# Kernel optimization log

Measured on AMD Instinct MI355X. Metric: run time of the kernel, lower is better.

Reference implementation:

```python
"""Hybrid autoregressive decoder trunk with parallel head groups.

Each of DEPTH layers: h = RMSNorm(x); one combined input projection of h whose
columns are partitioned among three head groups (multi-head latent attention with
decoupled rotary key, differential attention with ALiBi, RWKV-7 time mixing) plus
a SiLU gate path of the full mixing width. Each group output is multiplied by its
slice of SiLU(gate); the groups are concatenated, mapped by one output projection
and added to the residual stream. A final RMSNorm closes the trunk.

Inputs:  x (BATCH, SEQ, D_MODEL) float32, positions (SEQ,) int32, per-layer
         weights stacked on a leading DEPTH axis (RWKV value-residual weights on a
         leading DEPTH-1 axis, used by layers 1..DEPTH-1).
Output:  (BATCH, SEQ, D_MODEL).
"""
import math
import jax, jax.numpy as jnp
from jax import lax
import numpy as np

D_MODEL = 1024
BATCH = 16
SEQ = 2048
DEPTH = 2

F32 = jnp.float32
D_MIX = D_MODEL
NORM_EPS = 1e-6
Q_BLOCK = 128
MLA_HEADS = 6
MLA_NOPE = 64
MLA_ROPE = 32
MLA_V = 64
MLA_Q_RANK = 256
MLA_KV_RANK = 128
ROPE_THETA = 10000.0
MLA_W = MLA_HEADS * MLA_V
DIFF_HEADS = 4
DIFF_DH = 32
DIFF_W = DIFF_HEADS * 2 * DIFF_DH
DIFF_SUBLN_EPS = 1e-5
RW_HEADS = 6
RW_N = 64
RW_W = RW_HEADS * RW_N
RW_DECAY_RANK = 64
RW_AAA_RANK = 64
RW_MV_RANK = 32
RW_GN_EPS = 64e-5
RW_SHIFT_BASE = 3 * RW_W + RW_DECAY_RANK + RW_AAA_RANK
C_BASE = MLA_Q_RANK + MLA_KV_RANK + MLA_ROPE + 3 * DIFF_W + D_MIX + RW_SHIFT_BASE


def _split(t, sizes):
    return jnp.split(t, np.cumsum(sizes).tolist(), axis=-1)


def _rmsnorm(x, g, eps=NORM_EPS):
    xf = x.astype(F32)
    y = xf * lax.rsqrt(jnp.mean(xf * xf, axis=-1, keepdims=True) + eps) * g.astype(F32)
    return y.astype(x.dtype)


def _rope(t, positions):
    half = t.shape[-1] // 2
    inv = ROPE_THETA ** (-jnp.arange(half, dtype=F32) / half)
    ang = positions.astype(F32)[:, None] * inv[None, :]
    cos = jnp.cos(ang)[None, :, None, :]
    sin = jnp.sin(ang)[None, :, None, :]
    t = t.astype(F32)
    t1, t2 = t[..., :half], t[..., half:]
    return jnp.concatenate([t1 * cos - t2 * sin, t1 * sin + t2 * cos], axis=-1)


def _causal_mask(q0, kend):
    q_idx = q0 + jnp.arange(Q_BLOCK)
    k_idx = jnp.arange(kend)
    return k_idx[None, :] <= q_idx[:, None]


def _alibi_slopes(n):
    return 2.0 ** (-8.0 * jnp.arange(1, n + 1, dtype=F32) / n)


def _mla_branch(cq, ckv, kpe, positions, g_q, g_kv, w_uq, w_ukv):
    B, S, _ = cq.shape
    dt = cq.dtype
    q = (_rmsnorm(cq, g_q) @ w_uq).reshape(B, S, MLA_HEADS, MLA_NOPE + MLA_ROPE)
    kv = (_rmsnorm(ckv, g_kv) @ w_ukv).reshape(B, S, MLA_HEADS, MLA_NOPE + MLA_V)
    q_nope, q_pe = q[..., :MLA_NOPE], q[..., MLA_NOPE:]
    k_nope, v = kv[..., :MLA_NOPE], kv[..., MLA_NOPE:]
    q_pe = _rope(q_pe, positions)
    k_pe = jnp.broadcast_to(_rope(kpe[:, :, None, :], positions), (B, S, MLA_HEADS, MLA_ROPE))
    q = jnp.concatenate([q_nope.astype(F32), q_pe], axis=-1).transpose(0, 2, 1, 3)
    k = jnp.concatenate([k_nope.astype(F32), k_pe], axis=-1).transpose(0, 2, 1, 3)
    v = v.astype(F32).transpose(0, 2, 1, 3)
    scale = (MLA_NOPE + MLA_ROPE) ** -0.5
    outs = []
    for q0 in range(0, S, Q_BLOCK):
        kend = q0 + Q_BLOCK
        s = jnp.einsum('bhqd,bhkd->bhqk', q[:, :, q0:kend], k[:, :, :kend]) * scale
        s = jnp.where(_causal_mask(q0, kend), s, -jnp.inf)
        p = jax.nn.softmax(s, axis=-1)
        outs.append(jnp.einsum('bhqk,bhkd->bhqd', p, v[:, :, :kend]))
    o = jnp.concatenate(outs, axis=2)
    return o.transpose(0, 2, 1, 3).reshape(B, S, MLA_W).astype(dt)


def _diff_branch(q, k, v, positions, lam, g_sub, layer):
    B, S, _ = q.shape
    dt = q.dtype
    q = q.astype(F32).reshape(B, S, DIFF_HEADS, 2, DIFF_DH).transpose(0, 2, 3, 1, 4)
    k = k.astype(F32).reshape(B, S, DIFF_HEADS, 2, DIFF_DH).transpose(0, 2, 3, 1, 4)
    v = v.astype(F32).reshape(B, S, DIFF_HEADS, 2 * DIFF_DH).transpose(0, 2, 1, 3)
    lam = lam.astype(F32)
    lam_init = 0.8 - 0.6 * math.exp(-0.3 * (layer + 1))
    lam_full = jnp.exp(jnp.sum(lam[0] * lam[1])) - jnp.exp(jnp.sum(lam[2] * lam[3])) + lam_init
    slopes = _alibi_slopes(DIFF_HEADS)[None, :, None, None, None]
    pos = positions.astype(F32)
    scale = DIFF_DH ** -0.5
    outs = []
    for q0 in range(0, S, Q_BLOCK):
        kend = q0 + Q_BLOCK
        s = jnp.einsum('bhmqd,bhmkd->bhmqk', q[:, :, :, q0:kend], k[:, :, :, :kend]) * scale
        dist = jnp.abs(pos[q0:kend, None] - pos[None, :kend])
        s = s - slopes * dist
        s = jnp.where(_causal_mask(q0, kend), s, -jnp.inf)
        p = jax.nn.softmax(s, axis=-1)
        a = p[:, :, 0] - lam_full * p[:, :, 1]
        outs.append(jnp.einsum('bhqk,bhkd->bhqd', a, v[:, :, :kend]))
    o = jnp.concatenate(outs, axis=2)
    o = _rmsnorm(o, g_sub, DIFF_SUBLN_EPS) * (1.0 - lam_init)
    return o.transpose(0, 2, 1, 3).reshape(B, S, DIFF_W).astype(dt)


def _wkv7_scan(r, w, k, v, a, b):
    B, S, H, N = r.shape

    def step(state, inp):
        r_t, w_t, k_t, v_t, a_t, b_t = inp
        sa = jnp.einsum('bhvk,bhk->bhv', state, a_t)
        state = (state * w_t[:, :, None, :] + sa[..., None] * b_t[:, :, None, :]
                 + v_t[..., None] * k_t[:, :, None, :])
        return state, jnp.einsum('bhvk,bhk->bhv', state, r_t)

    xs = tuple(jnp.moveaxis(t, 1, 0) for t in (r, w, k, v, a, b))
    _, ys = lax.scan(step, jnp.zeros((B, H, N, N), F32), xs)
    return jnp.moveaxis(ys, 0, 1)


def _rwkv7_branch(p, mu, w0, w2, a0, a2, k_k, k_a, r_k, ln_w, ln_b, v_first, v0, v2):
    B, S, _ = p.shape
    dt = p.dtype
    p = p.astype(F32)
    prev = jnp.pad(p, ((0, 0), (1, 0), (0, 0)))[:, :S]
    xs = p + (prev - p) * mu.astype(F32)
    r, k, v, hw, ha, hv = _split(xs, [RW_W, RW_W, RW_W, RW_DECAY_RANK, RW_AAA_RANK])
    w = -jax.nn.softplus(-(w0 + jnp.tanh(hw) @ w2)) - 0.5
    a = jax.nn.sigmoid(a0 + ha @ a2)
    if v_first is None:
        v_first = v
    else:
        v = v + (v_first - v) * jax.nn.sigmoid(v0 + hv @ v2)
    heads = lambda t: t.reshape(B, S, RW_HEADS, RW_N)
    kk = heads(k * k_k)
    kk = kk / jnp.maximum(jnp.sqrt(jnp.sum(kk * kk, axis=-1, keepdims=True)), 1e-12)
    k = k * (1.0 + (a - 1.0) * k_a)
    r, k, v, a = heads(r), heads(k), heads(v), heads(a)
    decay = jnp.exp(-jnp.exp(heads(w)))
    y = _wkv7_scan(r, decay, k, v, -kk, kk * a)
    mean = jnp.mean(y, axis=-1, keepdims=True)
    var = jnp.mean(jnp.square(y - mean), axis=-1, keepdims=True)
    y = ((y - mean) * lax.rsqrt(var + RW_GN_EPS) * ln_w.reshape(RW_HEADS, RW_N)
         + ln_b.reshape(RW_HEADS, RW_N))
    y = y + jnp.sum(r * k * r_k, axis=-1, keepdims=True) * v
    return y.reshape(B, S, RW_W).astype(dt), v_first


def setup_inputs(seed: int = 0) -> dict:
    key = jax.random.key(seed)
    ks = iter(jax.random.split(key, 32))
    normal = lambda shape, scale: jax.random.normal(next(ks), shape, F32) * scale
    gain = lambda shape: 1.0 + normal(shape, 0.02)
    uniform = lambda shape, lo, hi: jax.random.uniform(next(ks), shape, F32, lo, hi)
    L, Lv = DEPTH, DEPTH - 1
    x = normal((BATCH, SEQ, D_MODEL), 1.0)
    offset = jax.random.randint(next(ks), (), 0, 4096, dtype=jnp.int32)
    positions = offset + jnp.arange(SEQ, dtype=jnp.int32)
    return {
        'x': x,
        'positions': positions,
        'pre_g': gain((L, D_MODEL)),
        'w_in': normal((L, D_MODEL, C_BASE), D_MODEL ** -0.5),
        'w_in_vres': normal((Lv, D_MODEL, RW_MV_RANK), D_MODEL ** -0.5),
        'w_out': normal((L, D_MIX, D_MODEL), D_MIX ** -0.5),
        'mla_gq': gain((L, MLA_Q_RANK)),
        'mla_gkv': gain((L, MLA_KV_RANK)),
        'mla_wuq': normal((L, MLA_Q_RANK, MLA_HEADS * (MLA_NOPE + MLA_ROPE)), MLA_Q_RANK ** -0.5),
        'mla_wukv': normal((L, MLA_KV_RANK, MLA_HEADS * (MLA_NOPE + MLA_V)), MLA_KV_RANK ** -0.5),
        'diff_lam': normal((L, 4, DIFF_DH), 0.1),
        'diff_gsub': gain((L, 2 * DIFF_DH)),
        'rw_mu': uniform((L, RW_SHIFT_BASE), 0.0, 1.0),
        'rw_mu_vres': uniform((Lv, RW_MV_RANK), 0.0, 1.0),
        'rw_w0': uniform((L, RW_W), -6.0, -1.0),
        'rw_w2': normal((L, RW_DECAY_RANK, RW_W), RW_DECAY_RANK ** -0.5),
        'rw_a0': normal((L, RW_W), 0.1),
        'rw_a2': normal((L, RW_AAA_RANK, RW_W), RW_AAA_RANK ** -0.5),
        'rw_v0': 1.0 + normal((Lv, RW_W), 0.1),
        'rw_v2': normal((Lv, RW_MV_RANK, RW_W), RW_MV_RANK ** -0.5),
        'rw_kk': 0.85 + normal((L, RW_W), 0.02),
        'rw_ka': gain((L, RW_W)),
        'rw_rk': normal((L, RW_HEADS, RW_N), 0.1),
        'rw_lnw': gain((L, RW_W)),
        'rw_lnb': normal((L, RW_W), 0.02),
        'final_g': gain((D_MODEL,)),
    }


def reference(x, positions, pre_g, w_in, w_in_vres, w_out, mla_gq, mla_gkv, mla_wuq, mla_wukv,
              diff_lam, diff_gsub, rw_mu, rw_mu_vres, rw_w0, rw_w2, rw_a0, rw_a2, rw_v0, rw_v2,
              rw_kk, rw_ka, rw_rk, rw_lnw, rw_lnb, final_g):
    v_first = None
    for layer in range(DEPTH):
        h = _rmsnorm(x, pre_g[layer])
        if layer == 0:
            w_comb, mu = w_in[0], rw_mu[0]
            v0, v2 = None, None
        else:
            w_comb = jnp.concatenate([w_in[layer], w_in_vres[layer - 1]], axis=1)
            mu = jnp.concatenate([rw_mu[layer], rw_mu_vres[layer - 1]], axis=0)
            v0, v2 = rw_v0[layer - 1], rw_v2[layer - 1]
        proj = h @ w_comb
        cq, ckv, kpe, dq, dk, dv, gate, rw = _split(
            proj, [MLA_Q_RANK, MLA_KV_RANK, MLA_ROPE, DIFF_W, DIFF_W, DIFF_W, D_MIX])
        o_mla = _mla_branch(cq, ckv, kpe, positions, mla_gq[layer], mla_gkv[layer],
                            mla_wuq[layer], mla_wukv[layer])
        o_diff = _diff_branch(dq, dk, dv, positions, diff_lam[layer], diff_gsub[layer], layer)
        o_rw, v_first = _rwkv7_branch(rw, mu, rw_w0[layer], rw_w2[layer], rw_a0[layer], rw_a2[layer],
                                      rw_kk[layer], rw_ka[layer], rw_rk[layer], rw_lnw[layer],
                                      rw_lnb[layer], v_first, v0, v2)
        g_mla, g_diff, g_rw = _split(gate, [MLA_W, DIFF_W])
        mixed = jnp.concatenate([o_mla * jax.nn.silu(g_mla), o_diff * jax.nn.silu(g_diff),
                                 o_rw * jax.nn.silu(g_rw)], axis=-1)
        x = x + mixed @ w_out[layer]
    return _rmsnorm(x, final_g)
```

## Files before the change

### kernel.hip

```cpp
#include <hip/hip_runtime.h>
#include <hip/hip_cooperative_groups.h>
#include <cstdio>
#include <cstdint>
namespace cg = cooperative_groups;

#ifndef PROBE
#define PROBE 0
#endif
#ifndef MK_LAUNCHES
#define MK_LAUNCHES 1
#endif

typedef unsigned short bf16_t;
typedef short bf16x8 __attribute__((ext_vector_type(8)));
typedef float f32x4 __attribute__((ext_vector_type(4)));
#define DI __device__ __forceinline__

constexpr int NB = 16, SEQ = 2048, T = NB * SEQ, DM = 1024;
constexpr int NP = 3584;
constexpr int LDPA = 1536;
constexpr int LDPB = 1728;
constexpr int NPHASE = 9;
constexpr int LDS_BYTES = 73728 + 1024 + 1024;
constexpr int NTH = 256;
// ... 6 lines not shown
constexpr size_t SZ_WO = (size_t)1024 * 1024 * 2;
constexpr size_t OFF_WO = OFF_WC + 2 * SZ_WC;
constexpr size_t SZ_WUQ = (size_t)640 * 256 * 2;
constexpr size_t OFF_WUQ = OFF_WO + 2 * SZ_WO;
constexpr size_t SZ_WUKV = (size_t)768 * 128 * 2;
constexpr size_t OFF_WUKV = OFF_WUQ + 2 * SZ_WUQ;
constexpr size_t SZ_L = (size_t)384 * 64 * 2;
constexpr size_t OFF_W2 = OFF_WUKV + 2 * SZ_WUKV;
constexpr size_t OFF_A2 = OFF_W2 + 2 * SZ_L;
constexpr size_t OFF_V2 = OFF_A2 + 2 * SZ_L;
constexpr size_t OFF_R1 = OFF_V2 + SZ_L;
constexpr size_t SZ_QK = (size_t)T * 576 * 2;
constexpr size_t OFF_PA = OFF_R1 + 2 * SZ_QK;
constexpr size_t OFF_R2 = OFF_PA + (size_t)T * LDPA * 2;
constexpr size_t OFF_VTM = OFF_R2 + (size_t)T * LDPB * 2;
constexpr size_t OFF_VTD = OFF_VTM + (size_t)T * 384 * 2;
constexpr size_t SZ_SC = (size_t)T * 384 * 2;
constexpr size_t OFF_SC = OFF_VTD + (size_t)T * 256 * 2;
constexpr size_t OFF_LA = OFF_SC + 6 * SZ_SC;
constexpr size_t OFF_CU = OFF_LA + (size_t)T * 192 * 2;
constexpr size_t WS_END = OFF_CU + 3 * 4096 * 4;
static_assert(OFF_R1 % 256 == 0, "align");

struct KP { const float* in[26]; float* out; unsigned char* ws; int ph_lo, ph_hi; };

DI unsigned f2bf(float f) { unsigned u = __float_as_uint(f); return (u + 0x7fffu + ((u >> 16) & 1u)) >> 16; }
DI float bf2f(bf16_t h) { return __uint_as_float(((unsigned)h) << 16); }
typedef __bf16 bf2v_t __attribute__((ext_vector_type(2)));
typedef float f2v_t __attribute__((ext_vector_type(2)));
DI unsigned pk2(float a, float b) { f2v_t f = {a, b}; return __builtin_bit_cast(unsigned, __builtin_convertvector(f, bf2v_t)); }
DI void store4bf(bf16_t* p, f32x4 v) { uint2 u; u.x = pk2(v[0], v[1]); u.y = pk2(v[2], v[3]); *(uint2*)p = u; }
DI f32x4 up4(uint2 u) { f32x4 r; r[0] = __uint_as_float(u.x << 16); r[1] = __uint_as_float(u.x & 0xffff0000u); r[2] = __uint_as_float(u.y << 16); r[3] = __uint_as_float(u.y & 0xffff0000u); return r; }
DI f32x4 load4bf(const bf16_t* p) { return up4(*(const uint2*)p); }
DI float wave_sum(float v) {
#pragma unroll
  for (int o = 1; o < 64; o <<= 1) v += __shfl_xor(v, o);
  return v;
}
DI float ex2(float x) { return __builtin_amdgcn_exp2f(x); }
DI float fexp(float x) { return __builtin_amdgcn_exp2f(x * 1.4426950408889634f); }
DI float sigm(float x) { return 1.f / (1.f + fexp(-x)); }
DI float silu(float x) { return x / (1.f + fexp(-x)); }
template <int CTRL> DI float dppmov(float x) { return __builtin_bit_cast(float, __builtin_amdgcn_update_dpp(0, __builtin_bit_cast(int, x), CTRL, 0xF, 0xF, true)); }
DI float rowsum16(float x) {
  x += dppmov<0xB1>(x);
  x += dppmov<0x4E>(x);
  x += dppmov<0x124>(x);
  x += dppmov<0x128>(x);
  return x;
}
DI int otid() { int t = threadIdx.x; asm volatile("" : "+v"(t)); return t; }
#define MFMA16(a, b, c) __builtin_amdgcn_mfma_f32_16x16x32_bf16((a), (b), (c), 0, 0, 0)

template <int MI, class Epi>
DI void gemm_tile(unsigned char* lds, const bf16_t* __restrict__ A, int lda, const bf16_t* __restrict__ Bt, int ldb, int K, int row0, int col0, const Epi& epi) {
  constexpr int BM = 32 * MI;
  constexpr int BUFE = (BM + 128) * 72;
  bf16_t* sbase = (bf16_t*)lds;
  const int tid = otid(), lane = tid & 63, w = tid >> 6, wm = w >> 1, wn = w & 1, lr = lane & 15, g = lane >> 4;
  const int sr = tid >> 3, skc = tid & 7;
  const bf16_t* gA = A + (size_t)(row0 + sr) * lda + skc * 8;
  const bf16_t* gB = Bt + (size_t)(col0 + sr) * ldb + skc * 8;
  uint4 ra0, ra1, ra2 = {0u, 0u, 0u, 0u}, ra3 = {0u, 0u, 0u, 0u}, rb0, rb1, rb2, rb3;
#define G_LOAD(k0_) do { ra0 = *(const uint4*)(gA + (k0_)); ra1 = *(const uint4*)(gA + (size_t)32 * lda + (k0_)); \
    if (MI == 4) { ra2 = *(const uint4*)(gA + (size_t)64 * lda + (k0_)); ra3 = *(const uint4*)(gA + (size_t)96 * lda + (k0_)); } \
    rb0 = *(const uint4*)(gB + (k0_)); rb1 = *(const uint4*)(gB + (size_t)32 * ldb + (k0_)); rb2 = *(const uint4*)(gB + (size_t)64 * ldb + (k0_)); rb3 = *(const uint4*)(gB + (size_t)96 * ldb + (k0_)); } while (0)
#define G_STORE(buf_) do { bf16_t* sA_ = sbase + (buf_) * BUFE; bf16_t* sB_ = sA_ + BM * 72; \
    *(uint4*)(sA_ + sr * 72 + skc * 8) = ra0; *(uint4*)(sA_ + (sr + 32) * 72 + skc * 8) = ra1; \
    if (MI == 4) { *(uint4*)(sA_ + (sr + 64) * 72 + skc * 8) = ra2; *(uint4*)(sA_ + (sr + 96) * 72 + skc * 8) = ra3; } \
    *(uint4*)(sB_ + sr * 72 + skc * 8) = rb0; *(uint4*)(sB_ + (sr + 32) * 72 + skc * 8) = rb1; *(uint4*)(sB_ + (sr + 64) * 72 + skc * 8) = rb2; *(uint4*)(sB_ + (sr + 96) * 72 + skc * 8) = rb3; } while (0)
  f32x4 acc[MI][4];
#pragma unroll
  for (int mi = 0; mi < MI; ++mi)
#pragma unroll
    for (int ni = 0; ni < 4; ++ni) acc[mi][ni] = (f32x4){0.f, 0.f, 0.f, 0.f};
  const int nk = K >> 6;
  G_LOAD(0);
  G_STORE(0);
  if (nk > 1) G_LOAD(64);
  __syncthreads();
  for (int kt = 0; kt < nk; ++kt) {
    const int cur = kt & 1;
    if (kt + 1 < nk) { G_STORE(cur ^ 1); if (kt + 2 < nk) G_LOAD((kt + 2) * 64); }
    const bf16_t* sA = sbase + cur * BUFE; const bf16_t* sB = sA + BM * 72;
// ... 48 lines not shown
    const float r = rs[row - row0]; v = v * r;
    const int head = col >> 7, c = col & 127;
    if (c < 64) store4bf(Km + (size_t)row * 576 + head * 96 + c, v);
    else {
      const int b = row >> 11, s = row & 2047;
      bf16_t* q = VtM + ((size_t)((b * 6 + head) * 64 + (c - 64))) * 2048 + s;
      q[0] = (bf16_t)f2bf(v[0]); q[2048] = (bf16_t)f2bf(v[1]); q[4096] = (bf16_t)f2bf(v[2]); q[6144] = (bf16_t)f2bf(v[3]);
    }
  }
};
struct EpiW {
  bf16_t* __restrict__ wbuf; const float* __restrict__ w0;
  DI void operator()(int row, int col, f32x4 v) const {
    f32x4 o;
#pragma unroll
    for (int i = 0; i < 4; ++i) { const float val = v[i] + w0[col + i]; const float wv = -__logf(1.f + fexp(-val)) - 0.5f; o[i] = -fexp(wv); }
    store4bf(wbuf + (size_t)row * 384 + col, o);
  }
};
struct EpiA {
  bf16_t* __restrict__ abuf; bf16_t* __restrict__ kbuf; const bf16_t* __restrict__ kraw; const float* __restrict__ a0; const float* __restrict__ ka;
  DI void operator()(int row, int col, f32x4 v) const {
    f32x4 kr = load4bf(kraw + (size_t)row * 384 + col), a, kn;
#pragma unroll
    for (int i = 0; i < 4; ++i) { a[i] = sigm(v[i] + a0[col + i]); kn[i] = kr[i] * (1.f + (a[i] - 1.f) * ka[col + i]); }
    store4bf(abuf + (size_t)row * 384 + col, a);
    store4bf(kbuf + (size_t)row * 384 + col, kn);
  }
};
struct EpiV {
  bf16_t* vbuf; const bf16_t* pB; const float* v0; const float* mu;
  DI void operator()(int row, int col, f32x4 v) const {
    const int s = row & 2047;
    f32x4 p = load4bf(pB + (size_t)row * LDPB + 416 + 768 + col), pr = (f32x4){0.f, 0.f, 0.f, 0.f};
    if (s > 0) pr = load4bf(pB + (size_t)(row - 1) * LDPB + 416 + 768 + col);
    f32x4 vf = load4bf(vbuf + (size_t)row * 384 + col), o;
#pragma unroll
    for (int i = 0; i < 4; ++i) { const float xv = p[i] + (pr[i] - p[i]) * mu[768 + col + i]; const float sg = sigm(v[i] + v0[col + i]); o[i] = xv + (vf[i] - xv) * sg; }
    store4bf(vbuf + (size_t)row * 384 + col, o);
  }
};
struct EpiOut {
  const float* xin; float* xout;
  DI void operator()(int row, int col, f32x4 v) const {
    const f32x4 x = *(const f32x4*)(xin + (size_t)row * 1024 + col);
    *(f32x4*)(xout + (size_t)row * 1024 + col) = x + v;
  }
};

DI void convT(const float* __restrict__ src, int K, int N, bf16_t* dst, int Kpad, int NR, const float* scale, int gt, int ngt) {
  const int kcN = Kpad >> 3, total = NR * kcN;
  for (int idx = gt; idx < total; idx += ngt) {
    const int n = idx % NR, kc = idx / NR; uint4 o = {0u, 0u, 0u, 0u};
    if (n < N) {
      float v[8];
#pragma unroll
      for (int j = 0; j < 8; ++j) { const int k = kc * 8 + j; v[j] = (k < K) ? src[(size_t)k * N + n] * (scale ? scale[k] : 1.f) : 0.f; }
      o.x = pk2(v[0], v[1]); o.y = pk2(v[2], v[3]); o.z = pk2(v[4], v[5]); o.w = pk2(v[6], v[7]);
    }
    *(uint4*)(dst + (size_t)n * Kpad + kc * 8) = o;
  }
}
DI void norm_rows_bf16(const float* x, const float* gain, bf16_t* hb, int rbeg, int rend, int gw, int ngw, int lane) {
  for (int row = rbeg + gw; row < rend; row += ngw) {
    const f32x4* xr = (const f32x4*)(x + (size_t)row * 1024) + lane;
    f32x4 v[4]; float s = 0.f;
#pragma unroll
    for (int j = 0; j < 4; ++j) { v[j] = xr[64 * j]; s += v[j][0] * v[j][0] + v[j][1] * v[j][1] + v[j][2] * v[j][2] + v[j][3] * v[j][3]; }
    const float rstd = 1.f / sqrtf(wave_sum(s) * (1.f / 1024.f) + 1e-6f);
#pragma unroll
    for (int j = 0; j < 4; ++j) { const f32x4 gg = *((const f32x4*)gain + lane + 64 * j); store4bf(hb + (size_t)row * 1024 + 4 * lane + 256 * j, v[j] * rstd * gg); }
  }
}

DI void p2_unit(unsigned char* lds, const KP& p, int l, int rt, int parts = 3) {
  unsigned char* ws = p.ws;
  const int tid = otid(), lane = tid & 63, w = tid >> 6, row0 = rt * 64;
  bf16_t* pB = (bf16_t*)(ws + OFF_R2);
  bf16_t* Qm = (bf16_t*)(ws + OFF_R1); bf16_t* Km = Qm + (size_t)T * 576;
  bf16_t* VtM = (bf16_t*)(ws + OFF_VTM);
  bf16_t* rbuf = (bf16_t*)(ws + OFF_SC); bf16_t* kbuf = rbuf + (size_t)T * 384; bf16_t* vbuf = kbuf + (size_t)T * 384;
  bf16_t* wbuf = vbuf + (size_t)T * 384; bf16_t* kkbuf = wbuf + (size_t)T * 384; bf16_t* abuf = kkbuf + (size_t)T * 384;
  bf16_t* LA = (bf16_t*)(ws + OFF_LA);
  const float* tab = (const float*)(ws + OFF_TAB);
  float* sRq = (float*)(lds + 73728); float* sRkv = sRq + 64;
  __syncthreads();
  if (parts & 1) {
    const int r = tid >> 2, part = tid & 3; const bf16_t* pr = pB + (size_t)(row0 + r) * LDPB;
    float sq = 0.f, sk = 0.f;
#pragma unroll
    for (int j = 0; j < 16; ++j) { f32x4 v = load4bf(pr + part * 64 + j * 4); sq += v[0] * v[0] + v[1] * v[1] + v[2] * v[2] + v[3] * v[3]; }
#pragma unroll
    for (int j = 0; j < 8; ++j) { f32x4 v = load4bf(pr + 256 + part * 32 + j * 4); sk += v[0] * v[0] + v[1] * v[1] + v[2] * v[2] + v[3] * v[3]; }
    sq += __shfl_xor(sq, 1); sq += __shfl_xor(sq, 2); sk += __shfl_xor(sk, 1); sk += __shfl_xor(sk, 2);
    if (part == 0) { sRq[r] = 1.f / sqrtf(sq * (1.f / 256.f) + 1e-6f); sRkv[r] = 1.f / sqrtf(sk * (1.f / 128.f) + 1e-6f); }
  }
  if (parts & 2) {
    const float* mu = p.in[12] + l * 1280; const float* kkw = p.in[20] + l * 384;
    float mur[6], muk[6], muv_[6], kkw_[6];
#pragma unroll
    for (int h = 0; h < 6; ++h) { mur[h] = mu[h * 64 + lane]; muk[h] = mu[384 + h * 64 + lane]; muv_[h] = mu[768 + h * 64 + lane]; kkw_[h] = kkw[h * 64 + lane]; }
    for (int t = w; t < 64; t += 4) {
      const int row = row0 + t, s = row & 2047;
      const bf16_t* pc = pB + (size_t)row * LDPB + 416 + lane;
      const bf16_t* pp = (s > 0) ? pc - LDPB : pc;
      const float pm = (s > 0) ? 1.f : 0.f;
      float cr[6], ck[6], cv[6], qr[6], qk[6], qv[6];
#pragma unroll
      for (int h = 0; h < 6; ++h) { cr[h] = bf2f(pc[h * 64]); ck[h] = bf2f(pc[384 + h * 64]); cv[h] = bf2f(pc[768 + h * 64]); qr[h] = bf2f(pp[h * 64]) * pm; qk[h] = bf2f(pp[384 + h * 64]) * pm; qv[h] = bf2f(pp[768 + h * 64]) * pm; }
#pragma unroll
      for (int h = 0; h < 6; ++h) {
        const float xr = cr[h] + (qr[h] - cr[h]) * mur[h], xk = ck[h] + (qk[h] - ck[h]) * muk[h], xv = cv[h] + (qv[h] - cv[h]) * muv_[h];
        const float kv_ = xk * kkw_[h]; const float ss = wave_sum(kv_ * kv_);
        const float kk = kv_ / fmaxf(sqrtf(ss), 1e-12f);
        const size_t o = (size_t)row * 384 + h * 64 + lane;
        rbuf[o] = (bf16_t)f2bf(xr); wbuf[o] = (bf16_t)f2bf(xk); kkbuf[o] = (bf16_t)f2bf(kk);
        if (l == 0) vbuf[o] = (bf16_t)f2bf(xv);
      }
    }
    const float* muv = p.in[13];
    if (tid < 192) {
      const int j = tid; const bool act = (j < 128) || (j < 160 && l > 0);
      const int sc_ = 1152 + j;
      const float m = (j < 128) ? mu[sc_] : (j < 160 ? muv[j - 128] : 0.f);
      for (int tb = 0; tb < 64; tb += 8) {
        float a[8], bq[8];
#pragma unroll
        for (int u = 0; u < 8; ++u) {
          const int row = row0 + tb + u, s = row & 2047;
          const bf16_t* pc = pB + (size_t)row * LDPB + 416 + sc_;
          a[u] = act ? bf2f(pc[0]) : 0.f; bq[u] = (act && s > 0) ? bf2f(pc[-LDPB]) : 0.f;
        }
#pragma unroll
        for (int u = 0; u < 8; ++u) {
          float val = a[u] + (bq[u] - a[u]) * m;
          if (j < 64) val = 1.f - 2.f / (fexp(2.f * val) + 1.f);
          LA[(size_t)(row0 + tb + u) * 192 + j] = (bf16_t)f2bf(val);
        }
      }
    }
  }
  __syncthreads();
  if (parts & 1) {
    const bf16_t* WuqT = (const bf16_t*)(ws + OFF_WUQ + l * SZ_WUQ);
    const bf16_t* WukvT = (const bf16_t*)(ws + OFF_WUKV + l * SZ_WUKV);
    EpiQ eq{Qm, sRq, row0};
    for (int ct = 0; ct < 5; ++ct) gemm_tile<2>(lds, pB, LDPB, WuqT, 256, 256, row0, ct * 128, eq);
    EpiKV ek{Km, VtM, sRkv, row0};
    for (int ct = 0; ct < 6; ++ct) gemm_tile<2>(lds, pB + 256, LDPB, WukvT, 128, 128, row0, ct * 128, ek);
  }
  if (parts & 2) {
    const bf16_t* w2T = (const bf16_t*)(ws + OFF_W2 + l * SZ_L);
    const bf16_t* a2T = (const bf16_t*)(ws + OFF_A2 + l * SZ_L);
    const bf16_t* v2T = (const bf16_t*)(ws + OFF_V2);
    EpiA ea{abuf, kbuf, wbuf, p.in[16] + l * 384, p.in[21] + l * 384};
    for (int ct = 0; ct < 3; ++ct) gemm_tile<2>(lds, LA + 64, 192, a2T, 64, 64, row0, ct * 128, ea);
    __syncthreads();
    EpiW ew{wbuf, p.in[14] + l * 384};
    for (int ct = 0; ct < 3; ++ct) gemm_tile<2>(lds, LA, 192, w2T, 64, 64, row0, ct * 128, ew);
    if (l > 0) {
      EpiV ev{vbuf, pB, p.in[18], p.in[12] + l * 1280};
      for (int ct = 0; ct < 3; ++ct) gemm_tile<2>(lds, LA + 128, 192, v2T, 64, 64, row0, ct * 128, ev);
    }
  }
  __syncthreads();
  if (parts & 1) {
    for (int idx = tid; idx < 64 * 16; idx += NTH) {
      const int r = idx >> 4, i = idx & 15, row = row0 + r, s = row & 2047;
      const float c = tab[s * 32 + i], sn = tab[s * 32 + 16 + i];
      bf16_t* q = Qm + (size_t)row * 576 + 64;
#pragma unroll
      for (int h = 0; h < 6; ++h) { const float t1 = bf2f(q[h * 96 + i]), t2 = bf2f(q[h * 96 + 16 + i]); q[h * 96 + i] = (bf16_t)f2bf(t1 * c - t2 * sn); q[h * 96 + 16 + i] = (bf16_t)f2bf(t1 * sn + t2 * c); }
      const float k1 = bf2f(pB[(size_t)row * LDPB + 384 + i]), k2 = bf2f(pB[(size_t)row * LDPB + 400 + i]);
      const bf16_t o1 = (bf16_t)f2bf(k1 * c - k2 * sn), o2 = (bf16_t)f2bf(k1 * sn + k2 * c);
      bf16_t* kq = Km + (size_t)row * 576 + 64;
#pragma unroll
      for (int h = 0; h < 6; ++h) { kq[h * 96 + i] = o1; kq[h * 96 + 16 + i] = o2; }
    }
  }
}

DI void scan_unit(unsigned char* lds, const KP& p, int unit) {
  unsigned char* ws = p.ws;
  float* sm = (float*)lds;
  const int tid = otid(), lane = tid & 63, w16 = tid >> 6, rg = lane >> 4, cg_ = lane & 15;
  const int hid = unit >> 1, half = unit & 1, b = hid / 6, h = hid - b * 6;
  const bf16_t* rbuf = (const bf16_t*)(ws + OFF_SC); const bf16_t* kbuf = rbuf + (size_t)T * 384; const bf16_t* vbuf = kbuf + (size_t)T * 384;
  const bf16_t* wbuf = vbuf + (size_t)T * 384; const bf16_t* kkbuf = wbuf + (size_t)T * 384; const bf16_t* abuf = kkbuf + (size_t)T * 384;
  bf16_t* ybuf = (bf16_t*)(ws + OFF_R2);
  const int st = tid >> 4, sp = tid & 15;
  const size_t gbase = ((size_t)b * 2048) * 384 + h * 64 + sp * 4;
  uint2 qw, qk, qkk, qa, qr, qv;
#define SCAN_LOAD(t0) do { const size_t o_ = gbase + (size_t)((t0) + st) * 384; qw = *(const uint2*)(wbuf + o_); qk = *(const uint2*)(kbuf + o_); qkk = *(const uint2*)(kkbuf + o_); \
    qa = *(const uint2*)(abuf + o_); qr = *(const uint2*)(rbuf + o_); qv = *(const uint2*)(vbuf + o_); } while (0)
  f32x4 S0 = (f32x4){0.f, 0.f, 0.f, 0.f}, S1 = (f32x4){0.f, 0.f, 0.f, 0.f};
  SCAN_LOAD(0);
  const int rowoff = half * 32 + w16 * 8 + rg * 2;
  bf16_t* yout = ybuf + ((size_t)b * 2048) * 384 + h * 64 + rowoff;
  __builtin_amdgcn_s_setprio(3);
  for (int ch = 0; ch < 128; ++ch) {
    __syncthreads();
    {
      float* d = sm + st * 400 + sp * 4;
      const f32x4 fw = up4(qw), fk = up4(qk), fkk = up4(qkk), fa = up4(qa), fr = up4(qr), fv = up4(qv);
      f32x4 dec;
#pragma unroll
      for (int i = 0; i < 4; ++i) dec[i] = fexp(fw[i]);
      const f32x4 bp = fkk * fa;
      float be = bp[0] * fr[0] + bp[1] * fr[1] + bp[2] * fr[2] + bp[3] * fr[3];
      float ka = fk[0] * fr[0] + fk[1] * fr[1] + fk[2] * fr[2] + fk[3] * fr[3];
      be = rowsum16(be); ka = rowsum16(ka);
      *(f32x4*)(d) = dec; *(f32x4*)(d + 64) = fk; *(f32x4*)(d + 128) = -fkk; *(f32x4*)(d + 192) = bp; *(f32x4*)(d + 256) = dec * fr; *(f32x4*)(d + 320) = fv;
      if (sp == 0) { sm[st * 400 + 384] = be; sm[st * 400 + 385] = ka; }
    }
    __syncthreads();
    if (ch + 1 < 128) SCAN_LOAD((ch + 1) * 16);
#pragma unroll 4
    for (int t = 0; t < 16; ++t) {
      const float* q = sm + t * 400;
      const f32x4 w4 = *(const f32x4*)(q + 4 * cg_), k4 = *(const f32x4*)(q + 64 + 4 * cg_), a4 = *(const f32x4*)(q + 128 + 4 * cg_);
      const f32x4 b4 = *(const f32x4*)(q + 192 + 4 * cg_), r4 = *(const f32x4*)(q + 256 + 4 * cg_);
      const float v0 = q[320 + rowoff], v1 = q[321 + rowoff], be = q[384], ka = q[385];
      float sa0 = S0[0] * a4[0] + S0[1] * a4[1] + S0[2] * a4[2] + S0[3] * a4[3];
      float sa1 = S1[0] * a4[0] + S1[1] * a4[1] + S1[2] * a4[2] + S1[3] * a4[3];
      float y0 = S0[0] * r4[0] + S0[1] * r4[1] + S0[2] * r4[2] + S0[3] * r4[3];
      float y1 = S1[0] * r4[0] + S1[1] * r4[1] + S1[2] * r4[2] + S1[3] * r4[3];
      sa0 = rowsum16(sa0); sa1 = rowsum16(sa1); y0 = rowsum16(y0); y1 = rowsum16(y1);
      S0 = S0 * w4 + (b4 * sa0 + k4 * v0);
      S1 = S1 * w4 + (b4 * sa1 + k4 * v1);
      y0 += sa0 * be + v0 * ka; y1 += sa1 * be + v1 * ka;
      if (cg_ == 0) *(unsigned*)(yout + (size_t)(ch * 16 + t) * 384) = pk2(y0, y1);
    }
  }
  __builtin_amdgcn_s_setprio(0);
#undef SCAN_LOAD
}

template <bool DIFF>
DI void attn_unit(unsigned char* lds, const bf16_t* __restrict__ Qb, const bf16_t* __restrict__ Kb, int ld, const bf16_t* __restrict__ Vt,
                  const bf16_t* __restrict__ gate, bf16_t* mixed, const int* __restrict__ pos, int qb, int h, int rowb,
                  float lam_full, float lam_init, const float* __restrict__ gsub) {
  constexpr int KS = DIFF ? 1 : 3, NM = DIFF ? 2 : 1, KW = DIFF ? 72 : 104, NQT = DIFF ? 1 : 2, QU = 64 * NQT;
  bf16_t* sK = (bf16_t*)lds; bf16_t* sV = sK + 64 * KW;
  const int tid = otid(), lane = tid & 63, w = tid >> 6, lr = lane & 15, g = lane >> 4;
  const int q0 = qb * QU, qw0 = q0 + 16 * NQT * w;
  bf16x8 qf[NM][NQT][KS];
#pragma unroll
  for (int m = 0; m < NM; ++m)
#pragma unroll
    for (int qt = 0; qt < NQT; ++qt)
#pragma unroll
      for (int ks = 0; ks < KS; ++ks) qf[m][qt][ks] = *(const bf16x8*)(Qb + (size_t)(qw0 + 16 * qt + lr) * ld + m * 32 + ks * 32 + g * 8);
  f32x4 O[NM][4][NQT]; float mrun[NM][NQT], lrun[NM][NQT];
#pragma unroll
  for (int m = 0; m < NM; ++m)
#pragma unroll
    for (int qt = 0; qt < NQT; ++qt) { mrun[m][qt] = -INFINITY; lrun[m][qt] = 0.f;
#pragma unroll
      for (int dt = 0; dt < 4; ++dt) O[m][dt][qt] = (f32x4){0.f, 0.f, 0.f, 0.f}; }
  float posq[2] = {0.f, 0.f};
  if (DIFF) { posq[0] = (float)pos[qw0 + lr]; if (NQT > 1) posq[1] = (float)pos[qw0 + 16 + lr]; }
  const float sc = DIFF ? (0.17677669529663687f * 1.4426950408889634f) : (0.10206207261596575f * 1.4426950408889634f);
  const float slope2 = DIFF ? ex2(-2.f * (float)(h + 1)) * 1.4426950408889634f : 0.f;
  const int nkt = (q0 + QU) / 64;
  const int vr = tid >> 3, vc = tid & 7;
// ... 27 lines not shown
          for (int qt = 0; qt < NQT; ++qt) s[kt][qt] = (f32x4){0.f, 0.f, 0.f, 0.f};
#pragma unroll
          for (int ks = 0; ks < KS; ++ks) {
            const bf16x8 kf = *(const bf16x8*)(sK + (16 * kt + lr) * KW + m * 32 + ks * 32 + g * 8);
#pragma unroll
            for (int qt = 0; qt < NQT; ++qt) s[kt][qt] = MFMA16(kf, qf[m][qt][ks], s[kt][qt]);
          }
        }
#pragma unroll
        for (int kt = 0; kt < 4; ++kt)
#pragma unroll
          for (int qt = 0; qt < NQT; ++qt)
#pragma unroll
            for (int i = 0; i < 4; ++i) {
              float v = s[kt][qt][i] * sc;
              if (DIFF) { const int pki = (i == 0) ? pk[kt].x : (i == 1) ? pk[kt].y : (i == 2) ? pk[kt].z : pk[kt].w; v -= slope2 * fabsf(posq[qt] - (float)pki); }
              s[kt][qt][i] = v;
            }
        if (domask) {
#pragma unroll
          for (int kt = 0; kt < 4; ++kt)
#pragma unroll
            for (int qt = 0; qt < NQT; ++qt)
#pragma unroll
              for (int i = 0; i < 4; ++i) if (64 * j + 16 * kt + 4 * g + i > qw0 + 16 * qt + lr) s[kt][qt][i] = -INFINITY;
        }
#pragma unroll
        for (int qt = 0; qt < NQT; ++qt) {
          float mx = -INFINITY;
#pragma unroll
          for (int kt = 0; kt < 4; ++kt)
#pragma unroll
            for (int i = 0; i < 4; ++i) mx = fmaxf(mx, s[kt][qt][i]);
          mx = fmaxf(mx, __shfl_xor(mx, 16)); mx = fmaxf(mx, __shfl_xor(mx, 32));
          const float mn = fmaxf(mrun[m][qt], mx), alpha = ex2(mrun[m][qt] - mn); mrun[m][qt] = mn;
          float ls = 0.f;
#pragma unroll
          for (int kt = 0; kt < 4; ++kt)
#pragma unroll
            for (int i = 0; i < 4; ++i) { const float pv = ex2(s[kt][qt][i] - mn); ls += pv; s[kt][qt][i] = pv; }
          lrun[m][qt] = lrun[m][qt] * alpha + ls;
#pragma unroll
          for (int dt = 0; dt < 4; ++dt) O[m][dt][qt] = O[m][dt][qt] * alpha;
        }
#pragma unroll
        for (int s2 = 0; s2 < 2; ++s2) {
          bf16x8 pf[NQT];
#pragma unroll
          for (int qt = 0; qt < NQT; ++qt) {
            uint4 u; u.x = pk2(s[2 * s2][qt][0], s[2 * s2][qt][1]); u.y = pk2(s[2 * s2][qt][2], s[2 * s2][qt][3]);
            u.z = pk2(s[2 * s2 + 1][qt][0], s[2 * s2 + 1][qt][1]); u.w = pk2(s[2 * s2 + 1][qt][2], s[2 * s2 + 1][qt][3]);
            pf[qt] = __builtin_bit_cast(bf16x8, u);
          }
#pragma unroll
          for (int dt = 0; dt < 4; ++dt) {
            const uint2 lo = *(const uint2*)(sV + (16 * dt + lr) * 72 + 32 * s2 + 4 * g), hi = *(const uint2*)(sV + (16 * dt + lr) * 72 + 32 * s2 + 16 + 4 * g);
            uint4 u; u.x = lo.x; u.y = lo.y; u.z = hi.x; u.w = hi.y;
            const bf16x8 vf = __builtin_bit_cast(bf16x8, u);
#pragma unroll
            for (int qt = 0; qt < NQT; ++qt) O[m][dt][qt] = MFMA16(vf, pf[qt], O[m][dt][qt]);
          }
        }
      }
    }
  }
#undef ATT_LOAD
#pragma unroll
  for (int qt = 0; qt < NQT; ++qt) {
    const size_t row = (size_t)rowb + qw0 + 16 * qt + lr;
    float inv[NM];
#pragma unroll
    for (int m = 0; m < NM; ++m) { float lt = lrun[m][qt]; lt += __shfl_xor(lt, 16); lt += __shfl_xor(lt, 32); inv[m] = 1.f / lt; }
    if (!DIFF) {
#pragma unroll
      for (int dt = 0; dt < 4; ++dt) {
        const int col = h * 64 + 16 * dt + 4 * g;
        const f32x4 gt = load4bf(gate + row * LDPA + 512 + col); f32x4 o = O[0][dt][qt] * inv[0];
#pragma unroll
        for (int i = 0; i < 4; ++i) o[i] *= silu(gt[i]);
        store4bf(mixed + row * 1024 + col, o);
      }
    } else {
      f32x4 o[4]; float ss = 0.f;
#pragma unroll
      for (int dt = 0; dt < 4; ++dt) { o[dt] = O[0][dt][qt] * inv[0] - O[NM - 1][dt][qt] * (lam_full * inv[NM - 1]); ss += o[dt][0] * o[dt][0] + o[dt][1] * o[dt][1] + o[dt][2] * o[dt][2] + o[dt][3] * o[dt][3]; }
      ss += __shfl_xor(ss, 16); ss += __shfl_xor(ss, 32);
      const float rs = (1.f / sqrtf(ss * (1.f / 64.f) + 1e-5f)) * (1.f - lam_init);
#pragma unroll
      for (int dt = 0; dt < 4; ++dt) {
        const int dvc = 16 * dt + 4 * g, col = h * 64 + dvc;
        const f32x4 gs = *(const f32x4*)(gsub + dvc); const f32x4 gt = load4bf(gate + row * LDPA + 512 + 384 + col);
        f32x4 r;
#pragma unroll
        for (int i = 0; i < 4; ++i) r[i] = o[dt][i] * rs * gs[i] * silu(gt[i]);
        store4bf(mixed + row * 1024 + 384 + col, r);
      }
    }
  }
}

DI void p4_unit(unsigned char* lds, const KP& p, int l, int rt) {
  unsigned char* ws = p.ws;
  const int tid = otid(), lane = tid & 63, w = tid >> 6, row0 = rt * 64;
  const bf16_t* rbuf = (const bf16_t*)(ws + OFF_SC); const bf16_t* kbuf = rbuf + (size_t)T * 384; const bf16_t* vbuf = kbuf + (size_t)T * 384;
  const bf16_t* ybuf = (const bf16_t*)(ws + OFF_R2); bf16_t* mixed = (bf16_t*)(ws + OFF_R2 + SZ_SC);
  const bf16_t* pA = (const bf16_t*)(ws + OFF_PA);
  const float* lnw = p.in[23] + l * 384; const float* lnb = p.in[24] + l * 384; const float* rk = p.in[22] + l * 384;
  {
    float lw[6], lb[6], rkk[6];
#pragma unroll
    for (int h = 0; h < 6; ++h) { lw[h] = lnw[h * 64 + lane]; lb[h] = lnb[h * 64 + lane]; rkk[h] = rk[h * 64 + lane]; }
    for (int t = w; t < 64; t += 4) {
      const int row = row0 + t; const size_t o = (size_t)row * 384 + lane;
      float y[6], r[6], k[6], v[6], gt[6];
#pragma unroll
      for (int h = 0; h < 6; ++h) { y[h] = bf2f(ybuf[o + h * 64]); r[h] = bf2f(rbuf[o + h * 64]); k[h] = bf2f(kbuf[o + h * 64]); v[h] = bf2f(vbuf[o + h * 64]); gt[h] = bf2f(pA[(size_t)row * LDPA + 512 + 640 + h * 64 + lane]); }
#pragma unroll
      for (int h = 0; h < 6; ++h) {
        const float mean = wave_sum(y[h]) * (1.f / 64.f); const float d = y[h] - mean; const float var = wave_sum(d * d) * (1.f / 64.f);
// ... 114 lines not shown
      convT(p.in[15] + (size_t)l * 64 * 384, 64, 384, (bf16_t*)(ws + OFF_W2 + l * SZ_L), 64, 384, nullptr, gt, ngt);
      convT(p.in[17] + (size_t)l * 64 * 384, 64, 384, (bf16_t*)(ws + OFF_A2 + l * SZ_L), 64, 384, nullptr, gt, ngt);
    }
    convT(p.in[19], 32, 384, (bf16_t*)(ws + OFF_V2), 64, 384, nullptr, gt, ngt);
    {
      float* tab = (float*)(ws + OFF_TAB); const int* pos = (const int*)p.in[1];
      for (int idx = gt; idx < 2048 * 16; idx += ngt) {
        const int s = idx >> 4, i = idx & 15;
        const float inv = exp2f(-(float)i * (13.287712379549449f / 16.f));
        const float ang = (float)pos[s] * inv;
        double rev = (double)ang * 0.15915494309189535; rev -= __builtin_rint(rev);
        tab[s * 32 + i] = __builtin_amdgcn_cosf((float)rev); tab[s * 32 + 16 + i] = __builtin_amdgcn_sinf((float)rev);
      }
    }
    norm_rows_bf16(p.in[0], p.in[2], (bf16_t*)(ws + OFF_R1), 0, T, bid * 4 + w, G * 4, lane);
  }
  SEAM(0);
#if PROBE == 8
  for (int i = 0; i < 10; ++i) grid.sync();
#endif
#if PROBE == 6
  if (RUN(0)) { norm_rows_bf16(p.in[0], p.in[2], (bf16_t*)(ws + OFF_R1), 0, T, bid * 4 + w, G * 4, lane); grid.sync(); }
#endif
  for (int l = 0; l < 2; ++l) {
    const int pb = 1 + 4 * l;
    if (RUN(pb)) {
      EpiRoute e{(bf16_t*)(ws + OFF_PA), (bf16_t*)(ws + OFF_R2), (bf16_t*)(ws + OFF_VTD), l ? 3520 : 3488};
      const bf16_t* hb = (const bf16_t*)(ws + OFF_R1); const bf16_t* Wc = (const bf16_t*)(ws + OFF_WC + l * SZ_WC);
      for (int rep = 0; rep < ((PROBE == 1 && l == 0) ? 2 : 1); ++rep)
      for (int u = bid; u < 256 * 28; u += G) { const int rt = u / 28, ct = u - rt * 28; gemm_tile<4>(lds, hb, 1024, Wc, 1024, 1024, rt * 128, ct * 128, e); }
    }
    SEAM(pb);
    if (RUN(pb + 1)) { for (int rt = bid; rt < 512; rt += G) p2_unit(lds, p, l, rt);
#if PROBE == 11 || PROBE == 12
      if (l == 0) { gbar((unsigned*)(ws + OFF_CTL) + 512, (unsigned)G); for (int rt = bid; rt < 512; rt += G) p2_unit(lds, p, l, rt, PROBE - 10); }
#endif
    }
    SEAM(pb + 1);
    if (RUN(pb + 2)) {
      p3_run(lds, &s_unit, p, l, l, true, true);
#if PROBE == 3
      if (l == 0) { grid.sync(); p3_run(lds, &s_unit, p, l, 2, true, false); }
#elif PROBE == 9
      if (l == 0) { grid.sync(); p3_run(lds, &s_unit, p, l, 2, true, true); }
#elif PROBE == 10
      if (l == 0) { grid.sync(); p3_run(lds, &s_unit, p, l, 2, false, true); }
#endif
    }
    SEAM(pb + 2);
    if (RUN(pb + 3)) { for (int rep = 0; rep < ((PROBE == 5 && l == 0) ? 2 : 1); ++rep) { if (rep) grid.sync(); for (int rt = bid; rt < 512; rt += G) p4_unit(lds, p, l, rt); } }
    SEAM(pb + 3);
  }
#undef RUN
#undef SEAM
}

extern "C" void kernel_launch(void* const* d_in, const int* in_sizes, int n_in, void* d_out, int out_size, void* d_ws, size_t ws_size, hipStream_t stream) {
  static int grid = 0;
  if (grid == 0) {
    if (n_in != 26 || ws_size < WS_END) { fprintf(stderr, "kernel_launch: need 26 inputs and %zu bytes of workspace (got %d, %zu)\n", (size_t)WS_END, n_in, ws_size); grid = -1; return; }
    int dev = 0, cus = 0, per_cu = 0;
    (void)hipGetDevice(&dev);
    (void)hipDeviceGetAttribute(&cus, hipDeviceAttributeMultiprocessorCount, dev);
    (void)hipFuncSetAttribute((const void*)mk_fwd, hipFuncAttributeMaxDynamicSharedMemorySize, LDS_BYTES);
    (void)hipOccupancyMaxActiveBlocksPerMultiprocessor(&per_cu, (const void*)mk_fwd, NTH, LDS_BYTES);
    if (per_cu > 2) per_cu = 2;
    if (per_cu < 1) { fprintf(stderr, "kernel_launch: occupancy query returned %d\n", per_cu); per_cu = 1; }
    grid = cus * per_cu;
// ... 16 lines not shown
```

Before: 3.625 ms.

## Use permlane swaps and DPP reductions, vectorize shift-mix, software-pipeline RWKV scan

Cross-lane reductions that used shuffles (wave_sum, softmax max/sum, the sub-LN sum and the p2 row norms) now use v_permlane16/32_swap and DPP moves. The RWKV shift-mix block in p2 is split into its own part, vectorized across all threads and made branchless. The RWKV-7 scan keeps its state as packed float2 pairs and prefetches the next timestep's operands from LDS ahead of use. The per-step y store is no longer guarded by cg_==0, so more lanes write the same value. New probe modes are added for timing the p2 sub-parts.

```diff
diff --git a/kernel.hip b/kernel.hip
--- a/kernel.hip
+++ b/kernel.hip
@@ -62,11 +62,6 @@
 DI void store4bf(bf16_t* p, f32x4 v) { uint2 u; u.x = pk2(v[0], v[1]); u.y = pk2(v[2], v[3]); *(uint2*)p = u; }
 DI f32x4 up4(uint2 u) { f32x4 r; r[0] = __uint_as_float(u.x << 16); r[1] = __uint_as_float(u.x & 0xffff0000u); r[2] = __uint_as_float(u.y << 16); r[3] = __uint_as_float(u.y & 0xffff0000u); return r; }
 DI f32x4 load4bf(const bf16_t* p) { return up4(*(const uint2*)p); }
-DI float wave_sum(float v) {
-#pragma unroll
-  for (int o = 1; o < 64; o <<= 1) v += __shfl_xor(v, o);
-  return v;
-}
 DI float ex2(float x) { return __builtin_amdgcn_exp2f(x); }
 DI float fexp(float x) { return __builtin_amdgcn_exp2f(x * 1.4426950408889634f); }
 DI float sigm(float x) { return 1.f / (1.f + fexp(-x)); }
@@ -80,6 +75,13 @@
   return x;
 }
 DI int otid() { int t = threadIdx.x; asm volatile("" : "+v"(t)); return t; }
+DI void swap16(unsigned& a, unsigned& b) { asm("s_nop 1\n\tv_permlane16_swap_b32 %0, %1" : "+v"(a), "+v"(b)); }
+DI void swap32(unsigned& a, unsigned& b) { asm("s_nop 1\n\tv_permlane32_swap_b32 %0, %1" : "+v"(a), "+v"(b)); }
+DI float xsum16(float x) { unsigned a = __float_as_uint(x), b = a; swap16(a, b); return __uint_as_float(a) + __uint_as_float(b); }
+DI float xsum32(float x) { unsigned a = __float_as_uint(x), b = a; swap32(a, b); return __uint_as_float(a) + __uint_as_float(b); }
+DI float xmax16(float x) { unsigned a = __float_as_uint(x), b = a; swap16(a, b); return fmaxf(__uint_as_float(a), __uint_as_float(b)); }
+DI float xmax32(float x) { unsigned a = __float_as_uint(x), b = a; swap32(a, b); return fmaxf(__uint_as_float(a), __uint_as_float(b)); }
+DI float wave_sum(float v) { return xsum32(xsum16(rowsum16(v))); }
 #define MFMA16(a, b, c) __builtin_amdgcn_mfma_f32_16x16x32_bf16((a), (b), (c), 0, 0, 0)
 
 template <int MI, class Epi>
@@ -194,8 +196,9 @@
   bf16_t* vbuf; const bf16_t* pB; const float* v0; const float* mu;
   DI void operator()(int row, int col, f32x4 v) const {
     const int s = row & 2047;
-    f32x4 p = load4bf(pB + (size_t)row * LDPB + 416 + 768 + col), pr = (f32x4){0.f, 0.f, 0.f, 0.f};
-    if (s > 0) pr = load4bf(pB + (size_t)(row - 1) * LDPB + 416 + 768 + col);
+    const bf16_t* pc = pB + (size_t)row * LDPB + 416 + 768 + col;
+    f32x4 p = load4bf(pc), pr = load4bf(s > 0 ? pc - LDPB : pc);
+    if (s == 0) pr = (f32x4){0.f, 0.f, 0.f, 0.f};
     f32x4 vf = load4bf(vbuf + (size_t)row * 384 + col), o;
 #pragma unroll
     for (int i = 0; i < 4; ++i) { const float xv = p[i] + (pr[i] - p[i]) * mu[768 + col + i]; const float sg = sigm(v[i] + v0[col + i]); o[i] = xv + (vf[i] - xv) * sg; }
@@ -235,7 +238,7 @@
   }
 }
 
-DI void p2_unit(unsigned char* lds, const KP& p, int l, int rt, int parts = 3) {
+DI void p2_unit(unsigned char* lds, const KP& p, int l, int rt, int parts = 15, bool dummy = false) {
   unsigned char* ws = p.ws;
   const int tid = otid(), lane = tid & 63, w = tid >> 6, row0 = rt * 64;
   bf16_t* pB = (bf16_t*)(ws + OFF_R2);
@@ -254,9 +257,10 @@
     for (int j = 0; j < 16; ++j) { f32x4 v = load4bf(pr + part * 64 + j * 4); sq += v[0] * v[0] + v[1] * v[1] + v[2] * v[2] + v[3] * v[3]; }
 #pragma unroll
     for (int j = 0; j < 8; ++j) { f32x4 v = load4bf(pr + 256 + part * 32 + j * 4); sk += v[0] * v[0] + v[1] * v[1] + v[2] * v[2] + v[3] * v[3]; }
-    sq += __shfl_xor(sq, 1); sq += __shfl_xor(sq, 2); sk += __shfl_xor(sk, 1); sk += __shfl_xor(sk, 2);
+    sq += dppmov<0xB1>(sq); sq += dppmov<0x4E>(sq); sk += dppmov<0xB1>(sk); sk += dppmov<0x4E>(sk);
     if (part == 0) { sRq[r] = 1.f / sqrtf(sq * (1.f / 256.f) + 1e-6f); sRkv[r] = 1.f / sqrtf(sk * (1.f / 128.f) + 1e-6f); }
   }
+  if (dummy) { rbuf = (bf16_t*)p.out; wbuf = rbuf + (size_t)T * 384; kkbuf = wbuf + (size_t)T * 384; vbuf = kkbuf + (size_t)T * 384; }
   if (parts & 2) {
     const float* mu = p.in[12] + l * 1280; const float* kkw = p.in[20] + l * 384;
     float mur[6], muk[6], muv_[6], kkw_[6];
@@ -280,26 +284,33 @@
         if (l == 0) vbuf[o] = (bf16_t)f2bf(xv);
       }
     }
+  }
+  if (parts & 4) {
+    const float* mu = p.in[12] + l * 1280;
     const float* muv = p.in[13];
-    if (tid < 192) {
-      const int j = tid; const bool act = (j < 128) || (j < 160 && l > 0);
-      const int sc_ = 1152 + j;
-      const float m = (j < 128) ? mu[sc_] : (j < 160 ? muv[j - 128] : 0.f);
-      for (int tb = 0; tb < 64; tb += 8) {
-        float a[8], bq[8];
-#pragma unroll
-        for (int u = 0; u < 8; ++u) {
-          const int row = row0 + tb + u, s = row & 2047;
-          const bf16_t* pc = pB + (size_t)row * LDPB + 416 + sc_;
-          a[u] = act ? bf2f(pc[0]) : 0.f; bq[u] = (act && s > 0) ? bf2f(pc[-LDPB]) : 0.f;
-        }
-#pragma unroll
-        for (int u = 0; u < 8; ++u) {
-          float val = a[u] + (bq[u] - a[u]) * m;
-          if (j < 64) val = 1.f - 2.f / (fexp(2.f * val) + 1.f);
-          LA[(size_t)(row0 + tb + u) * 192 + j] = (bf16_t)f2bf(val);
-        }
+    f32x4 cur[12], prv[12];
+#pragma unroll
+    for (int i = 0; i < 12; ++i) {
+      const int item = tid + 256 * i, r = item / 48, q = item - r * 48, row = row0 + r, s = row & 2047;
+      const int qc = q < 40 ? q : 39;
+      const bf16_t* pc = pB + (size_t)row * LDPB + 416 + 1152 + 4 * qc;
+      cur[i] = load4bf(pc); prv[i] = load4bf(s > 0 ? pc - LDPB : pc);
+    }
+#pragma unroll
+    for (int i = 0; i < 12; ++i) {
+      const int item = tid + 256 * i, r = item / 48, q = item - r * 48, row = row0 + r, s = row & 2047;
+      f32x4 o;
+#pragma unroll
+      for (int e = 0; e < 4; ++e) {
+        const int j = 4 * q + e;
+        const bool act = (j < 128) || (j < 160 && l > 0);
+        const float m = (j < 128) ? mu[1152 + j] : muv[(j < 160 ? j : 159) - 128];
+        const float pv = (s > 0) ? prv[i][e] : 0.f;
+        float val = cur[i][e] + (pv - cur[i][e]) * m;
+        if (j < 64) val = 1.f - 2.f / (fexp(2.f * val) + 1.f);
+        o[e] = act ? val : 0.f;
       }
+      store4bf(LA + (size_t)row * 192 + 4 * q, o);
     }
   }
   __syncthreads();
@@ -311,11 +322,11 @@
     EpiKV ek{Km, VtM, sRkv, row0};
     for (int ct = 0; ct < 6; ++ct) gemm_tile<2>(lds, pB + 256, LDPB, WukvT, 128, 128, row0, ct * 128, ek);
   }
-  if (parts & 2) {
+  if (parts & 8) {
     const bf16_t* w2T = (const bf16_t*)(ws + OFF_W2 + l * SZ_L);
     const bf16_t* a2T = (const bf16_t*)(ws + OFF_A2 + l * SZ_L);
     const bf16_t* v2T = (const bf16_t*)(ws + OFF_V2);
-    EpiA ea{abuf, kbuf, wbuf, p.in[16] + l * 384, p.in[21] + l * 384};
+    EpiA ea{dummy ? kkbuf : abuf, dummy ? vbuf : kbuf, wbuf, p.in[16] + l * 384, p.in[21] + l * 384};
     for (int ct = 0; ct < 3; ++ct) gemm_tile<2>(lds, LA + 64, 192, a2T, 64, 64, row0, ct * 128, ea);
     __syncthreads();
     EpiW ew{wbuf, p.in[14] + l * 384};
@@ -342,6 +353,7 @@
   }
 }
 
+struct ScanOps { f32x4 w, k, a, b, r; f2v_t v, bk; };
 DI void scan_unit(unsigned char* lds, const KP& p, int unit) {
   unsigned char* ws = p.ws;
   float* sm = (float*)lds;
@@ -355,7 +367,7 @@
   uint2 qw, qk, qkk, qa, qr, qv;
 #define SCAN_LOAD(t0) do { const size_t o_ = gbase + (size_t)((t0) + st) * 384; qw = *(const uint2*)(wbuf + o_); qk = *(const uint2*)(kbuf + o_); qkk = *(const uint2*)(kkbuf + o_); \
     qa = *(const uint2*)(abuf + o_); qr = *(const uint2*)(rbuf + o_); qv = *(const uint2*)(vbuf + o_); } while (0)
-  f32x4 S0 = (f32x4){0.f, 0.f, 0.f, 0.f}, S1 = (f32x4){0.f, 0.f, 0.f, 0.f};
+  f2v_t P0 = {0.f, 0.f}, P1 = {0.f, 0.f}, P2 = {0.f, 0.f}, P3 = {0.f, 0.f};
   SCAN_LOAD(0);
   const int rowoff = half * 32 + w16 * 8 + rg * 2;
   bf16_t* yout = ybuf + ((size_t)b * 2048) * 384 + h * 64 + rowoff;
@@ -377,22 +389,36 @@
     }
     __syncthreads();
     if (ch + 1 < 128) SCAN_LOAD((ch + 1) * 16);
-#pragma unroll 4
+#define SCAN_OPS(D, t_) do { const float* q_ = sm + (t_) * 400; D.w = *(const f32x4*)(q_ + 4 * cg_); D.k = *(const f32x4*)(q_ + 64 + 4 * cg_); D.a = *(const f32x4*)(q_ + 128 + 4 * cg_); \
+      D.b = *(const f32x4*)(q_ + 192 + 4 * cg_); D.r = *(const f32x4*)(q_ + 256 + 4 * cg_); D.v = *(const f2v_t*)(q_ + 320 + rowoff); D.bk = *(const f2v_t*)(q_ + 384); } while (0)
+    ScanOps cur, nxt;
+    SCAN_OPS(cur, 0); nxt = cur;
+#pragma unroll
     for (int t = 0; t < 16; ++t) {
-      const float* q = sm + t * 400;
-      const f32x4 w4 = *(const f32x4*)(q + 4 * cg_), k4 = *(const f32x4*)(q + 64 + 4 * cg_), a4 = *(const f32x4*)(q + 128 + 4 * cg_);
-      const f32x4 b4 = *(const f32x4*)(q + 192 + 4 * cg_), r4 = *(const f32x4*)(q + 256 + 4 * cg_);
-      const float v0 = q[320 + rowoff], v1 = q[321 + rowoff], be = q[384], ka = q[385];
-      float sa0 = S0[0] * a4[0] + S0[1] * a4[1] + S0[2] * a4[2] + S0[3] * a4[3];
-      float sa1 = S1[0] * a4[0] + S1[1] * a4[1] + S1[2] * a4[2] + S1[3] * a4[3];
-      float y0 = S0[0] * r4[0] + S0[1] * r4[1] + S0[2] * r4[2] + S0[3] * r4[3];
-      float y1 = S1[0] * r4[0] + S1[1] * r4[1] + S1[2] * r4[2] + S1[3] * r4[3];
-      sa0 = rowsum16(sa0); sa1 = rowsum16(sa1); y0 = rowsum16(y0); y1 = rowsum16(y1);
-      S0 = S0 * w4 + (b4 * sa0 + k4 * v0);
-      S1 = S1 * w4 + (b4 * sa1 + k4 * v1);
-      y0 += sa0 * be + v0 * ka; y1 += sa1 * be + v1 * ka;
-      if (cg_ == 0) *(unsigned*)(yout + (size_t)(ch * 16 + t) * 384) = pk2(y0, y1);
-    }
+      if (t < 15) SCAN_OPS(nxt, t + 1);
+      asm volatile("" ::: "memory");
+      const f32x4 w4 = cur.w, k4 = cur.k, a4 = cur.a, b4 = cur.b, r4 = cur.r; const f2v_t v2 = cur.v, bk = cur.bk;
+      const f2v_t sa = (P0 * a4[0] + P1 * a4[1]) + (P2 * a4[2] + P3 * a4[3]);
+      const f2v_t yd = (P0 * r4[0] + P1 * r4[1]) + (P2 * r4[2] + P3 * r4[3]);
+      const f2v_t vk0 = v2 * k4[0], vk1 = v2 * k4[1], vk2 = v2 * k4[2], vk3 = v2 * k4[3];
+      const f2v_t pw0 = P0 * w4[0], pw1 = P1 * w4[1], pw2 = P2 * w4[2], pw3 = P3 * w4[3];
+      float sa0 = sa[0], sa1 = sa[1];
+      sa0 += dppmov<0xB1>(sa0); sa1 += dppmov<0xB1>(sa1);
+      sa0 += dppmov<0x4E>(sa0); sa1 += dppmov<0x4E>(sa1);
+      sa0 += dppmov<0x124>(sa0); sa1 += dppmov<0x124>(sa1);
+      sa0 += dppmov<0x128>(sa0); sa1 += dppmov<0x128>(sa1);
+      const f2v_t sa2 = {sa0, sa1};
+      P0 = pw0 + (sa2 * b4[0] + vk0); P1 = pw1 + (sa2 * b4[1] + vk1); P2 = pw2 + (sa2 * b4[2] + vk2); P3 = pw3 + (sa2 * b4[3] + vk3);
+      float y0 = yd[0], y1 = yd[1];
+      y0 += dppmov<0xB1>(y0); y1 += dppmov<0xB1>(y1);
+      y0 += dppmov<0x4E>(y0); y1 += dppmov<0x4E>(y1);
+      y0 += dppmov<0x124>(y0); y1 += dppmov<0x124>(y1);
+      y0 += dppmov<0x128>(y0); y1 += dppmov<0x128>(y1);
+      y0 += sa0 * bk[0] + v2[0] * bk[1]; y1 += sa1 * bk[0] + v2[1] * bk[1];
+      *(unsigned*)(yout + (size_t)(ch * 16 + t) * 384) = pk2(y0, y1);
+      cur = nxt;
+    }
+#undef SCAN_OPS
   }
   __builtin_amdgcn_s_setprio(0);
 #undef SCAN_LOAD
@@ -486,7 +512,7 @@
           for (int kt = 0; kt < 4; ++kt)
 #pragma unroll
             for (int i = 0; i < 4; ++i) mx = fmaxf(mx, s[kt][qt][i]);
-          mx = fmaxf(mx, __shfl_xor(mx, 16)); mx = fmaxf(mx, __shfl_xor(mx, 32));
+          mx = xmax32(xmax16(mx));
           const float mn = fmaxf(mrun[m][qt], mx), alpha = ex2(mrun[m][qt] - mn); mrun[m][qt] = mn;
           float ls = 0.f;
 #pragma unroll
@@ -524,7 +550,7 @@
     const size_t row = (size_t)rowb + qw0 + 16 * qt + lr;
     float inv[NM];
 #pragma unroll
-    for (int m = 0; m < NM; ++m) { float lt = lrun[m][qt]; lt += __shfl_xor(lt, 16); lt += __shfl_xor(lt, 32); inv[m] = 1.f / lt; }
+    for (int m = 0; m < NM; ++m) { const float lt = xsum32(xsum16(lrun[m][qt])); inv[m] = 1.f / lt; }
     if (!DIFF) {
 #pragma unroll
       for (int dt = 0; dt < 4; ++dt) {
@@ -538,7 +564,7 @@
       f32x4 o[4]; float ss = 0.f;
 #pragma unroll
       for (int dt = 0; dt < 4; ++dt) { o[dt] = O[0][dt][qt] * inv[0] - O[NM - 1][dt][qt] * (lam_full * inv[NM - 1]); ss += o[dt][0] * o[dt][0] + o[dt][1] * o[dt][1] + o[dt][2] * o[dt][2] + o[dt][3] * o[dt][3]; }
-      ss += __shfl_xor(ss, 16); ss += __shfl_xor(ss, 32);
+      ss = xsum32(xsum16(ss));
       const float rs = (1.f / sqrtf(ss * (1.f / 64.f) + 1e-5f)) * (1.f - lam_init);
 #pragma unroll
       for (int dt = 0; dt < 4; ++dt) {
@@ -719,8 +745,12 @@
     }
     SEAM(pb);
     if (RUN(pb + 1)) { for (int rt = bid; rt < 512; rt += G) p2_unit(lds, p, l, rt);
-#if PROBE == 11 || PROBE == 12
-      if (l == 0) { gbar((unsigned*)(ws + OFF_CTL) + 512, (unsigned)G); for (int rt = bid; rt < 512; rt += G) p2_unit(lds, p, l, rt, PROBE - 10); }
+#if PROBE == 13
+      if (l == 0) { gbar((unsigned*)(ws + OFF_CTL) + 512, (unsigned)G); for (int rt = bid; rt < 512; rt += G) p2_unit(lds, p, l, rt, 2, true); }
+#elif PROBE == 15
+      if (l == 0) { gbar((unsigned*)(ws + OFF_CTL) + 512, (unsigned)G); for (int rt = bid; rt < 512; rt += G) p2_unit(lds, p, l, rt, 8, true); }
+#elif PROBE == 14
+      if (l == 0) { gbar((unsigned*)(ws + OFF_CTL) + 512, (unsigned)G); for (int rt = bid; rt < 512; rt += G) p2_unit(lds, p, l, rt, 4, false); }
 #endif
     }
     SEAM(pb + 1);
```

Result: faster. 3.294 ms (-9.1%).
